# Optimization experiments

Hardware: AMD Instinct MI355X
Metric: run time of the kernel (lower is better)

## Reference

```python
"""Hybrid diffusion / flow-matching backbone trunk over latent tokens.

Each of DEPTH layers is one pre-RMSNorm, adaLN-modulated sub-layer with two parallel token mixers
that read the same normalised input through ONE combined input projection:
  A) grouped-query attention with per-head RMS-normalised q/k and 2-D axial rotary positions
     (bidirectional, 128-query blocks; latent queries see all latent keys plus all context keys
     in one softmax, context queries see only context keys),
  B) bidirectional real-gated linear recurrent unit (RG-LRU) after a centred width-4 depthwise
     convolution, one scan per direction with its own gates/decay; each latent scan starts from
     that direction's final context state.
Each branch is multiplied by a SiLU gate path, projected to D_MODEL, the branches are merged with
per-channel sigmoid gates from the input, then one output projection and a gated residual.
Context tokens are an un-noised prefix through the same weights, modulated by c_ctx instead of c.

Inputs: x (BATCH, SEQ, D_MODEL), c (BATCH, D_MODEL), ctx (BATCH, CTX_LEN, D_MODEL), c_ctx (D_MODEL,),
plus per-layer weights stacked along a leading DEPTH axis.
Output: latent stream (BATCH, SEQ, D_MODEL).
"""
import jax, jax.numpy as jnp
from jax import lax


D_MODEL = 1024
BATCH = 4
SEQ = 4096
DEPTH = 4

GRID_W = 64
CTX_LEN = 256
HEAD_DIM = 64
N_Q_HEADS = 16
N_KV_HEADS = 4
Q_PER_KV = N_Q_HEADS // N_KV_HEADS
D_ATTN = N_Q_HEADS * HEAD_DIM
D_KV = N_KV_HEADS * HEAD_DIM
D_LRU = D_MODEL
LRU_BLOCKS = 16
LRU_BLOCK = D_LRU // LRU_BLOCKS
CONV_W = 4
CONV_PAD_LEFT = 2
LRU_C = 8.0
ROPE_THETA = 10000.0
Q_BLOCK = 128
EPS = 1e-6
D_IN = 2 * D_ATTN + 2 * D_KV + 2 * D_LRU + 2 * D_MODEL


def rmsnorm(u, g):
    u32 = u.astype(jnp.float32)
    y = u32 * lax.rsqrt(jnp.mean(u32 * u32, axis=-1, keepdims=True) + EPS)
    return (y * g.astype(jnp.float32)).astype(u.dtype)


def modulation(cond, w_mod, b_mod):
    m = jax.nn.silu(cond) @ w_mod + b_mod
    shift, scale, gate = jnp.split(m, 3, axis=-1)
    if cond.ndim == 2:
        shift, scale, gate = shift[:, None, :], scale[:, None, :], gate[:, None, :]
    return shift, scale, gate


def split_proj(p):
    sizes = (D_ATTN, D_KV, D_KV, D_ATTN, D_LRU, D_LRU, 2 * D_MODEL)
    points = [sum(sizes[:i + 1]) for i in range(len(sizes) - 1)]
    return jnp.split(p, points, axis=-1)


def axial_rope(u, rows, cols):
    half = HEAD_DIM // 2
    quarter = half // 2
    freqs = ROPE_THETA ** (-jnp.arange(quarter, dtype=jnp.float32) / quarter)

    def rot(seg, pos):
        ang = pos.astype(jnp.float32)[:, None] * freqs
        cos = jnp.cos(ang)[None, :, None, :]
        sin = jnp.sin(ang)[None, :, None, :]
        s = seg.astype(jnp.float32)
        s1, s2 = s[..., :quarter], s[..., quarter:]
        return jnp.concatenate([s1 * cos - s2 * sin, s2 * cos + s1 * sin], axis=-1)

    out = jnp.concatenate([rot(u[..., :half], rows), rot(u[..., half:], cols)], axis=-1)
    return out.astype(u.dtype)


def gqa(q, k, v):
    s = jnp.einsum('bqkgd,bskd->bkgqs', q, k).astype(jnp.float32)
    p = jax.nn.softmax(s, axis=-1).astype(v.dtype)
    return jnp.einsum('bkgqs,bskd->bqkgd', p, v)


def latent_attention(q, k_all, v_all):
    B, n = q.shape[0], q.shape[1]
    nb = n // Q_BLOCK
    qb = q.reshape(B, nb, Q_BLOCK, N_KV_HEADS, Q_PER_KV, HEAD_DIM).swapaxes(0, 1)
    o = lax.map(lambda qblk: gqa(qblk, k_all, v_all), qb)
    return o.swapaxes(0, 1).reshape(B, n, D_ATTN)


def centred_conv(u, w, b):
    n = u.shape[1]
    up = jnp.pad(u, ((0, 0), (CONV_PAD_LEFT, CONV_W - 1 - CONV_PAD_LEFT), (0, 0)))
    out = up[:, 0:n] * w[0]
    for j in range(1, CONV_W):
        out = out + up[:, j:j + n] * w[j]
    return out + b


def block_diag(u, w):
    ub = u.reshape(u.shape[:-1] + (LRU_BLOCKS, LRU_BLOCK))
    return jnp.einsum('bnhi,hij->bnhj', ub, w).reshape(u.shape)


def lru_coeffs(u, w_gates, b_gates, lam):
    u32 = u.astype(jnp.float32)
    r = jax.nn.sigmoid(block_diag(u32, w_gates[0].astype(jnp.float32)) + b_gates[0].astype(jnp.float32))
    i = jax.nn.sigmoid(block_diag(u32, w_gates[1].astype(jnp.float32)) + b_gates[1].astype(jnp.float32))
    log_a = -LRU_C * r * jax.nn.softplus(-lam.astype(jnp.float32))
    a = jnp.exp(log_a)
    b = jnp.sqrt(-jnp.expm1(2.0 * log_a)) * (i * u32)
    return a, b


def _scan_combine(left, right):
    a1, b1 = left
    a2, b2 = right
    return a1 * a2, a2 * b1 + b2


def linear_scan(a, b, h0, reverse):
    if h0 is not None:
        idx = -1 if reverse else 0
        b = b.at[:, idx].add(a[:, idx] * h0)
    _, h = lax.associative_scan(_scan_combine, (a, b), reverse=reverse, axis=1)
    return h


def lru_branch(u_ctx, u_lat, conv_w, conv_b, w_gates, b_gates, lam, need_ctx):
    uc = centred_conv(u_ctx, conv_w, conv_b)
    ul = centred_conv(u_lat, conv_w, conv_b)
    h_ctx_dirs, h_lat_dirs = [], []
    for d, rev in enumerate((False, True)):
        a_c, b_c = lru_coeffs(uc, w_gates[d], b_gates[d], lam[d])
        h_c = linear_scan(a_c, b_c, None, rev)
        h_end = h_c[:, 0] if rev else h_c[:, -1]
        a_l, b_l = lru_coeffs(ul, w_gates[d], b_gates[d], lam[d])
        h_lat_dirs.append(linear_scan(a_l, b_l, h_end, rev))
        h_ctx_dirs.append(h_c)
    y_lat = (h_lat_dirs[0] + h_lat_dirs[1]).astype(u_lat.dtype)
    y_ctx = (h_ctx_dirs[0] + h_ctx_dirs[1]).astype(u_ctx.dtype) if need_ctx else None
    return y_ctx, y_lat


def merge_branches(o_attn, g_attn, o_lru, g_lru, g_merge, w_a_out, w_b_out, w_out):
    ya = (o_attn * jax.nn.silu(g_attn)) @ w_a_out
    yb = (o_lru * jax.nn.silu(g_lru)) @ w_b_out
    gma, gmb = jnp.split(g_merge, 2, axis=-1)
    return (jax.nn.sigmoid(gma) * ya + jax.nn.sigmoid(gmb) * yb) @ w_out


def setup_inputs(seed: int = 0) -> dict:
    key = jax.random.key(seed)
    ks = jax.random.split(key, 20)

    def nrm(k, shape, s):
        return jax.random.normal(k, shape, jnp.float32) * s

    a0 = jax.random.uniform(ks[14], (DEPTH, 2, D_LRU), jnp.float32, minval=0.9, maxval=0.999)
    return {
        "x": nrm(ks[0], (BATCH, SEQ, D_MODEL), 1.0),
        "c": nrm(ks[1], (BATCH, D_MODEL), 1.0),
        "ctx": nrm(ks[2], (BATCH, CTX_LEN, D_MODEL), 1.0),
        "c_ctx": nrm(ks[3], (D_MODEL,), 1.0),
        "norm_g": 1.0 + nrm(ks[4], (DEPTH, D_MODEL), 0.05),
        "w_mod": nrm(ks[5], (DEPTH, D_MODEL, 3 * D_MODEL), 0.5 * D_MODEL ** -0.5),
        "b_mod": nrm(ks[6], (DEPTH, 3 * D_MODEL), 0.01),
        "w_in": nrm(ks[7], (DEPTH, D_MODEL, D_IN), D_MODEL ** -0.5),
        "q_norm_g": 1.0 + nrm(ks[8], (DEPTH, HEAD_DIM), 0.05),
        "k_norm_g": 1.0 + nrm(ks[9], (DEPTH, HEAD_DIM), 0.05),
        "conv_w": nrm(ks[10], (DEPTH, CONV_W, D_LRU), CONV_W ** -0.5),
        "conv_b": nrm(ks[11], (DEPTH, D_LRU), 0.01),
        "lru_gate_w": nrm(ks[12], (DEPTH, 2, 2, LRU_BLOCKS, LRU_BLOCK, LRU_BLOCK), LRU_BLOCK ** -0.5),
        "lru_gate_b": nrm(ks[13], (DEPTH, 2, 2, D_LRU), 0.01),
        "lru_lambda": jnp.log(a0) - jnp.log1p(-a0),
        "w_a_out": nrm(ks[15], (DEPTH, D_ATTN, D_MODEL), D_ATTN ** -0.5),
        "w_b_out": nrm(ks[16], (DEPTH, D_LRU, D_MODEL), D_LRU ** -0.5),
        "w_out": nrm(ks[17], (DEPTH, D_MODEL, D_MODEL), D_MODEL ** -0.5),
    }


def reference(x, c, ctx, c_ctx, norm_g, w_mod, b_mod, w_in, q_norm_g, k_norm_g, conv_w, conv_b,
              lru_gate_w, lru_gate_b, lru_lambda, w_a_out, w_b_out, w_out):
    B, n, _ = x.shape
    L = ctx.shape[1]
    ROWS = n // GRID_W
    rows = jnp.broadcast_to(jnp.arange(ROWS)[:, None], (ROWS, GRID_W)).reshape(-1)
    cols = jnp.broadcast_to(jnp.arange(GRID_W)[None, :], (ROWS, GRID_W)).reshape(-1)
    scale = HEAD_DIM ** -0.5

    for l in range(DEPTH):
        need_ctx = l < DEPTH - 1
        sh_l, sc_l, gt_l = modulation(c, w_mod[l], b_mod[l])
        sh_c, sc_c, gt_c = modulation(c_ctx, w_mod[l], b_mod[l])
        h_lat = rmsnorm(x, norm_g[l]) * (1.0 + sc_l) + sh_l
        h_ctx = rmsnorm(ctx, norm_g[l]) * (1.0 + sc_c) + sh_c

        q_l, k_l, v_l, ga_l, u_l, gb_l, gm_l = split_proj(h_lat @ w_in[l])
        q_c, k_c, v_c, ga_c, u_c, gb_c, gm_c = split_proj(h_ctx @ w_in[l])

        q_l = axial_rope(rmsnorm(q_l.reshape(B, n, N_Q_HEADS, HEAD_DIM), q_norm_g[l]), rows, cols) * scale
        k_l = axial_rope(rmsnorm(k_l.reshape(B, n, N_KV_HEADS, HEAD_DIM), k_norm_g[l]), rows, cols)
        v_l = v_l.reshape(B, n, N_KV_HEADS, HEAD_DIM)
        k_c = rmsnorm(k_c.reshape(B, L, N_KV_HEADS, HEAD_DIM), k_norm_g[l])
        v_c = v_c.reshape(B, L, N_KV_HEADS, HEAD_DIM)
        k_all = jnp.concatenate([k_c, k_l], axis=1)
        v_all = jnp.concatenate([v_c, v_l], axis=1)
        o_lat = latent_attention(q_l, k_all, v_all)

        lru_c, lru_l = lru_branch(u_c, u_l, conv_w[l], conv_b[l], lru_gate_w[l], lru_gate_b[l],
                                  lru_lambda[l], need_ctx)

        x = x + gt_l * merge_branches(o_lat, ga_l, lru_l, gb_l, gm_l, w_a_out[l], w_b_out[l], w_out[l])

        if need_ctx:
            q_c = rmsnorm(q_c.reshape(B, L, N_Q_HEADS, HEAD_DIM), q_norm_g[l]) * scale
            o_ctx = gqa(q_c.reshape(B, L, N_KV_HEADS, Q_PER_KV, HEAD_DIM), k_c, v_c).reshape(B, L, D_ATTN)
            ctx = ctx + gt_c * merge_branches(o_ctx, ga_c, lru_c, gb_c, gm_c, w_a_out[l], w_b_out[l], w_out[l])

    return x
```

## Files before the change

kernel.hip:

```cpp
#include <hip/hip_runtime.h>
#include <hip/hip_cooperative_groups.h>
#include <stdint.h>
#include <stdio.h>
namespace cg = cooperative_groups;

#ifndef MULTI
#define MULTI 0
#endif

#ifndef DUPMASK
#define DUPMASK 0
#endif
#define DI __device__ __forceinline__
typedef unsigned short bf16_t;
typedef __attribute__((ext_vector_type(8))) short bf16x8;
typedef __attribute__((ext_vector_type(4))) short s16x4;
typedef __attribute__((ext_vector_type(4))) float f32x4;
typedef __attribute__((ext_vector_type(16))) float f32x16;

constexpr int DM = 1024;
constexpr int NBATCH = 4;
constexpr int SEQ = 4096;
constexpr int CTXL = 256;
constexpr int TOK = SEQ + CTXL;
// ... 640 lines not shown
  float loA[8], loB[8], hiA[8], hiB[8];
#pragma unroll
  for (int k = 0; k < 8; ++k) {
    float pA = __shfl_xor(cA[k], 32), pB = __shfl_xor(cB[k], 32);
    loA[k] = hh ? pA : cA[k]; loB[k] = hh ? pB : cB[k];
    hiA[k] = hh ? cA[k] : pA; hiB[k] = hh ? cB[k] : pB;
  }
  if (pass == 1) {
    float A = 1.f, B = 0.f;
    if (dir == 0) {
#pragma unroll
      for (int k = 0; k < 8; ++k) { B = loA[k] * B + loB[k]; A *= loA[k]; B = hiA[k] * B + hiB[k]; A *= hiA[k]; }
    } else {
#pragma unroll
      for (int k = 7; k >= 0; --k) { B = hiA[k] * B + hiB[k]; A *= hiA[k]; B = loA[k] * B + loB[k]; A *= loA[k]; }
    }
    if (hh == 0) {
      float2* ag = (float2*)p.agg + ((size_t)(b * 2 + dir) * NCHUNK + chunk) * 1024 + gch;
      *ag = float2{A, B};
    }
    __syncthreads();
    return;
  }
  float st[8];
  {
    float h = hin;
    if (dir == 0) {
#pragma unroll
      for (int k = 0; k < 8; ++k) {
        float s_lo = h; h = loA[k] * h + loB[k];
        float s_hi = h; h = hiA[k] * h + hiB[k];
        st[k] = hh ? s_hi : s_lo;
      }
    } else {
#pragma unroll
      for (int k = 7; k >= 0; --k) {
        float s_hi = h; h = hiA[k] * h + hiB[k];
        float s_lo = h; h = loA[k] * h + loB[k];
        st[k] = hh ? s_hi : s_lo;
      }
    }
  }
#pragma unroll
  for (int k = 0; k < 8; ++k) {
    const int T = k >> 2, g = k & 3;
    float h = st[k];
    if (dir == 0) {
#pragma unroll
      for (int e = 0; e < 4; ++e) { h = ar[T][4 * g + e] * h + ai[T][4 * g + e]; ar[T][4 * g + e] = h; }
    } else {
#pragma unroll
      for (int e = 3; e >= 0; --e) { h = ar[T][4 * g + e] * h + ai[T][4 * g + e]; ar[T][4 * g + e] = h; }
    }
  }
  if (dir == 0) {
#pragma unroll
    for (int T = 0; T < 2; ++T)
#pragma unroll
      for (int reg = 0; reg < 16; ++reg) {
        const int t = 32 * T + (reg & 3) + 8 * (reg >> 2) + 4 * hh;
        ybuf[t * 64 + jj] = ar[T][reg];
      }
  }
  __syncthreads();
  if (dir == 1) {
#pragma unroll
    for (int T = 0; T < 2; ++T)
#pragma unroll
      for (int reg = 0; reg < 16; ++reg) {
        const int t = 32 * T + (reg & 3) + 8 * (reg >> 2) + 4 * hh;
        ybuf[t * 64 + jj] += ar[T][reg];
      }
  }
  __syncthreads();
  {
    const int tok = tid >> 2, cg4 = tid & 3;
    bf16_t* gp = p.P + (rowbase + t0 + tok) * DIN + C_GB + blk * 64 + cg4 * 16;
    const float* yp = ybuf + tok * 64 + cg4 * 16;
#pragma unroll
    for (int hq = 0; hq < 2; ++hq) {
      uint4 g = *(const uint4*)(gp + 8 * hq);
      uint4 o;
      o.x = pack2(yp[8 * hq + 0] * silu(bflo(g.x)), yp[8 * hq + 1] * silu(bfhi(g.x)));
      o.y = pack2(yp[8 * hq + 2] * silu(bflo(g.y)), yp[8 * hq + 3] * silu(bfhi(g.y)));
      o.z = pack2(yp[8 * hq + 4] * silu(bflo(g.z)), yp[8 * hq + 5] * silu(bfhi(g.z)));
      o.w = pack2(yp[8 * hq + 6] * silu(bflo(g.w)), yp[8 * hq + 7] * silu(bfhi(g.w)));
      if (!dry) *(uint4*)(gp + 8 * hq) = o;
    }
  }
  __syncthreads();
}

DI void lru1_run(const Params& p, int l, int j0, int nb, int n_l, char* smem) {
  if (j0 >= n_l) return;
  float* ucf = (float*)smem;
  bf16_t* ucb = (bf16_t*)(smem + 16384);
  bf16_t* us = (bf16_t*)(smem + 25600);
  typedef unsigned u32x4 __attribute__((ext_vector_type(4)));
  const int tid = opaque_tid(), w = tid >> 6, lane = tid & 63, r = lane & 31, hh = lane >> 5;
  const int dir = w >> 1, chh = w & 1;
  const int jj = 32 * chh + r;
  const int blk = j0 & 15;
  const int gch = blk * 64 + jj;
  bf16x8 wbr[4], wbi[4];
  {
    const bf16_t* gw = p.Wg + (size_t)((dir * 2 + 0) * 16 + blk) * 4096 + jj * 64 + 8 * hh;
#pragma unroll
    for (int s = 0; s < 4; ++s) { wbr[s] = *(const bf16x8*)(gw + 16 * s); wbi[s] = *(const bf16x8*)(gw + 16 * 4096 + 16 * s); }
  }
  const float brr = p.gate_b[((l * 2 + dir) * 2 + 0) * 1024 + gch];
  const float bii = p.gate_b[((l * 2 + dir) * 2 + 1) * 1024 + gch];
  const float xl = -p.lam[(l * 2 + dir) * 1024 + gch];
  const float sp = fmaxf(xl, 0.f) + log1pf(expf(-fabsf(xl)));
  const int cch = tid & 63, tg = tid >> 6;
  const float* cw = p.conv_w + (size_t)l * 4 * 1024 + blk * 64 + cch;
  const float w0 = cw[0], w1 = cw[1024], w2 = cw[2048], w3 = cw[3072];
  const float cb = p.conv_b[l * 1024 + blk * 64 + cch];
  u32x4 pu0, pu1, pu2;
#define LRU_LOADU(J) { \
    const int rest_ = (J) >> 4; const int chunk_ = rest_ % NCHUNK, b_ = rest_ / NCHUNK; const int t0_ = chunk_ * 64; \
    const int lo_ = (t0_ < CTXL) ? 0 : CTXL, hi_ = (t0_ < CTXL) ? CTXL : TOK; \
    const bf16_t* ub_ = p.P + ((size_t)b_ * TOK) * DIN + C_U + blk * 64; \
    { const int c_ = tid; const int t_ = t0_ - 2 + (c_ >> 3); pu0 = u32x4{0u, 0u, 0u, 0u}; if (t_ >= lo_ && t_ < hi_) pu0 = *(const u32x4*)(ub_ + (size_t)t_ * DIN + (c_ & 7) * 8); } \
    { const int c_ = tid + 256; const int t_ = t0_ - 2 + (c_ >> 3); pu1 = u32x4{0u, 0u, 0u, 0u}; if (t_ >= lo_ && t_ < hi_) pu1 = *(const u32x4*)(ub_ + (size_t)t_ * DIN + (c_ & 7) * 8); } \
    { const int c_ = tid + 512; const int t_ = t0_ - 2 + (c_ >> 3); pu2 = u32x4{0u, 0u, 0u, 0u}; if (c_ < 536 && t_ >= lo_ && t_ < hi_) pu2 = *(const u32x4*)(ub_ + (size_t)t_ * DIN + (c_ & 7) * 8); } }
  LRU_LOADU(j0)
  for (int j = j0; j < n_l; j += nb) {
    const int rest = j >> 4;
    const int chunk = rest % NCHUNK, b = rest / NCHUNK;
    const int item_index = (b * NCHUNK + chunk) * 16 + blk;
    *(u32x4*)(us + (tid >> 3) * 64 + (tid & 7) * 8) = pu0;
    *(u32x4*)(us + ((tid + 256) >> 3) * 64 + (tid & 7) * 8) = pu1;
    if (tid + 512 < 536) *(u32x4*)(us + ((tid + 512) >> 3) * 64 + (tid & 7) * 8) = pu2;
    __syncthreads();
    if (j + nb < n_l) LRU_LOADU(j + nb)
    {
      float x0 = bf2f(us[(16 * tg + 0) * 64 + cch]), x1 = bf2f(us[(16 * tg + 1) * 64 + cch]), x2 = bf2f(us[(16 * tg + 2) * 64 + cch]);
#pragma unroll
      for (int i = 0; i < 16; ++i) {
        float x3 = bf2f(us[(16 * tg + i + 3) * 64 + cch]);
        float o = x0 * w0;
        o += x1 * w1; o += x2 * w2; o += x3 * w3; o += cb;
        const int tok = 16 * tg + i;
        ucf[tok * 64 + cch] = o;
        ucb[tok * 72 + cch] = (bf16_t)f2bf(o);
        x0 = x1; x1 = x2; x2 = x3;
      }
    }
    __syncthreads();
    f32x16 ar[2], ai[2];
#pragma unroll
    for (int T = 0; T < 2; ++T)
#pragma unroll
      for (int i = 0; i < 16; ++i) { ar[T][i] = 0.f; ai[T][i] = 0.f; }
#pragma unroll
    for (int s = 0; s < 4; ++s)
#pragma unroll
      for (int T = 0; T < 2; ++T) {
        bf16x8 a = *(const bf16x8*)(ucb + (32 * T + r) * 72 + 16 * s + 8 * hh);
        ar[T] = mfma32(a, wbr[s], ar[T]);
        ai[T] = mfma32(a, wbi[s], ai[T]);
      }
    bf16_t* labp = p.lab + (size_t)item_index * 16384 + dir * 8192 + jj * 64;
#pragma unroll
    for (int T = 0; T < 2; ++T)
#pragma unroll
      for (int half = 0; half < 2; ++half) {
        float lv[8], bv[8];
#pragma unroll
        for (int e = 0; e < 8; ++e) {
          const int reg = 8 * half + e;
          const int t = 32 * T + (reg & 3) + 8 * (reg >> 2) + 4 * hh;
          const float ucv = ucf[t * 64 + jj];
          const float rg = sigm(ar[T][reg] + brr);
          const float ig = sigm(ai[T][reg] + bii);
          const float la2 = (-8.f * 1.4426950408889634f) * rg * sp;
          const float a = __builtin_amdgcn_exp2f(la2);
          lv[e] = la2;
          bv[e] = __builtin_amdgcn_sqrtf(fmaxf(1.f - a * a, 0.f)) * (ig * ucv);
        }
        uint4 pl, pbv;
        pl.x = pack2(lv[0], lv[1]); pl.y = pack2(lv[2], lv[3]); pl.z = pack2(lv[4], lv[5]); pl.w = pack2(lv[6], lv[7]);
        pbv.x = pack2(bv[0], bv[1]); pbv.y = pack2(bv[2], bv[3]); pbv.z = pack2(bv[4], bv[5]); pbv.w = pack2(bv[6], bv[7]);
        {
          bf16_t* lp = labp + 32 * T + 16 * half + 4 * hh;
          *(uint2*)(lp) = uint2{pl.x, pl.y};
          *(uint2*)(lp + 8) = uint2{pl.z, pl.w};
          *(uint2*)(lp + 4096) = uint2{pbv.x, pbv.y};
          *(uint2*)(lp + 4096 + 8) = uint2{pbv.z, pbv.w};
        }
        ar[T][8 * half + 0] = __builtin_amdgcn_exp2f(bflo(pl.x)); ar[T][8 * half + 1] = __builtin_amdgcn_exp2f(bfhi(pl.x));
        ar[T][8 * half + 2] = __builtin_amdgcn_exp2f(bflo(pl.y)); ar[T][8 * half + 3] = __builtin_amdgcn_exp2f(bfhi(pl.y));
        ar[T][8 * half + 4] = __builtin_amdgcn_exp2f(bflo(pl.z)); ar[T][8 * half + 5] = __builtin_amdgcn_exp2f(bfhi(pl.z));
        ar[T][8 * half + 6] = __builtin_amdgcn_exp2f(bflo(pl.w)); ar[T][8 * half + 7] = __builtin_amdgcn_exp2f(bfhi(pl.w));
        ai[T][8 * half + 0] = bflo(pbv.x); ai[T][8 * half + 1] = bfhi(pbv.x); ai[T][8 * half + 2] = bflo(pbv.y); ai[T][8 * half + 3] = bfhi(pbv.y);
        ai[T][8 * half + 4] = bflo(pbv.z); ai[T][8 * half + 5] = bfhi(pbv.z); ai[T][8 * half + 6] = bflo(pbv.w); ai[T][8 * half + 7] = bfhi(pbv.w);
      }
    float cA[8], cB[8];
#pragma unroll
    for (int k = 0; k < 8; ++k) {
      const int T = k >> 2, g = k & 3;
      float A = 1.f, B = 0.f;
      if (dir == 0) {
#pragma unroll
        for (int e = 0; e < 4; ++e) { float a = ar[T][4 * g + e]; B = a * B + ai[T][4 * g + e]; A *= a; }
      } else {
#pragma unroll
        for (int e = 3; e >= 0; --e) { float a = ar[T][4 * g + e]; B = a * B + ai[T][4 * g + e]; A *= a; }
      }
      cA[k] = A; cB[k] = B;
    }
    float A = 1.f, B = 0.f;
    if (dir == 0) {
#pragma unroll
      for (int k = 0; k < 8; ++k) {
        const float pA = __shfl_xor(cA[k], 32), pB = __shfl_xor(cB[k], 32);
        const float loA = hh ? pA : cA[k], loB = hh ? pB : cB[k], hiA = hh ? cA[k] : pA, hiB = hh ? cB[k] : pB;
        B = loA * B + loB; A *= loA; B = hiA * B + hiB; A *= hiA;
      }
    } else {
#pragma unroll
      for (int k = 7; k >= 0; --k) {
        const float pA = __shfl_xor(cA[k], 32), pB = __shfl_xor(cB[k], 32);
        const float loA = hh ? pA : cA[k], loB = hh ? pB : cB[k], hiA = hh ? cA[k] : pA, hiB = hh ? cB[k] : pB;
        B = hiA * B + hiB; A *= hiA; B = loA * B + loB; A *= loA;
      }
    }
    if (hh == 0) {
      float2* ag = (float2*)p.agg + ((size_t)(b * 2 + dir) * NCHUNK + chunk) * 1024 + gch;
      *ag = float2{A, B};
    }
    __syncthreads();
  }
#undef LRU_LOADU
}

DI void lru2_wave(const Params& p, int wi, bool last, bool dry) {
  const int lane = opaque_tid() & 63;
  const int blk = wi & 15, rest = wi >> 4;
  const int chunk = rest % NCHUNK, b = rest / NCHUNK;
  if (last && chunk < 4) return;
  const int gch = blk * 64 + lane;
  const float2* ag0 = (const float2*)p.agg + ((size_t)(b * 2 + 0) * NCHUNK) * 1024 + gch;
  const float2* ag1 = (const float2*)p.agg + ((size_t)(b * 2 + 1) * NCHUNK) * 1024 + gch;
  float hf = fold_range(ag0, 0, chunk, 1, 0.f);
  float hr = 0.f;
  if (chunk < 4) {
    hr = fold_range(ag1, 3, 3 - chunk, -1, hr);
  } else {
    hr = fold_range(ag1, 3, 4, -1, hr);
    hr = fold_range(ag1, NCHUNK - 1, NCHUNK - 1 - chunk, -1, hr);
  }
  const bf16_t* lp = p.lab + (size_t)wi * 16384 + lane * 64;
  float y[64];
  {
    uint4 la[8], bb[8];
#pragma unroll
    for (int q = 0; q < 8; ++q) { la[q] = *(const uint4*)(lp + q * 8); bb[q] = *(const uint4*)(lp + 4096 + q * 8); }
    float h = hf;
#pragma unroll
    for (int q = 0; q < 8; ++q) {
      h = __builtin_amdgcn_exp2f(bflo(la[q].x)) * h + bflo(bb[q].x); y[8 * q + 0] = h;
      h = __builtin_amdgcn_exp2f(bfhi(la[q].x)) * h + bfhi(bb[q].x); y[8 * q + 1] = h;
      h = __builtin_amdgcn_exp2f(bflo(la[q].y)) * h + bflo(bb[q].y); y[8 * q + 2] = h;
      h = __builtin_amdgcn_exp2f(bfhi(la[q].y)) * h + bfhi(bb[q].y); y[8 * q + 3] = h;
      h = __builtin_amdgcn_exp2f(bflo(la[q].z)) * h + bflo(bb[q].z); y[8 * q + 4] = h;
      h = __builtin_amdgcn_exp2f(bfhi(la[q].z)) * h + bfhi(bb[q].z); y[8 * q + 5] = h;
      h = __builtin_amdgcn_exp2f(bflo(la[q].w)) * h + bflo(bb[q].w); y[8 * q + 6] = h;
      h = __builtin_amdgcn_exp2f(bfhi(la[q].w)) * h + bfhi(bb[q].w); y[8 * q + 7] = h;
    }
  }
  {
    uint4 la[8], bb[8];
#pragma unroll
    for (int q = 0; q < 8; ++q) { la[q] = *(const uint4*)(lp + 8192 + q * 8); bb[q] = *(const uint4*)(lp + 8192 + 4096 + q * 8); }
    float h = hr;
#pragma unroll
    for (int q = 7; q >= 0; --q) {
      h = __builtin_amdgcn_exp2f(bfhi(la[q].w)) * h + bfhi(bb[q].w); y[8 * q + 7] += h;
      h = __builtin_amdgcn_exp2f(bflo(la[q].w)) * h + bflo(bb[q].w); y[8 * q + 6] += h;
      h = __builtin_amdgcn_exp2f(bfhi(la[q].z)) * h + bfhi(bb[q].z); y[8 * q + 5] += h;
      h = __builtin_amdgcn_exp2f(bflo(la[q].z)) * h + bflo(bb[q].z); y[8 * q + 4] += h;
      h = __builtin_amdgcn_exp2f(bfhi(la[q].y)) * h + bfhi(bb[q].y); y[8 * q + 3] += h;
      h = __builtin_amdgcn_exp2f(bflo(la[q].y)) * h + bflo(bb[q].y); y[8 * q + 2] += h;
      h = __builtin_amdgcn_exp2f(bfhi(la[q].x)) * h + bfhi(bb[q].x); y[8 * q + 1] += h;
      h = __builtin_amdgcn_exp2f(bflo(la[q].x)) * h + bflo(bb[q].x); y[8 * q + 0] += h;
    }
  }
  bf16_t* gp = p.P + ((size_t)b * TOK + (size_t)chunk * 64) * DIN + C_GB + blk * 64 + lane;
#pragma unroll
  for (int t0 = 0; t0 < 64; t0 += 16) {
    bf16_t g[16];
#pragma unroll
    for (int i = 0; i < 16; ++i) g[i] = gp[(size_t)(t0 + i) * DIN];
#pragma unroll
    for (int i = 0; i < 16; ++i) {
      const float o = y[t0 + i] * silu(bf2f(g[i]));
      if (!dry) gp[(size_t)(t0 + i) * DIN] = (bf16_t)f2bf(o);
    }
  }
}

template <bool FAST>
DI void attn_item_t(const Params& p, int b, int hq, int qt0, int nkeys, char* smem, bool dry, bool primed, bf16x8 (&qf)[4],
                    int nb_, int nhq, int nqt0) {
  typedef bf16_t (*kv_t)[64][72];
  kv_t Ks = (kv_t)smem;
  kv_t Vs = (kv_t)(smem + 2 * 64 * 72 * 2);
  const int tid = opaque_tid(), w = tid >> 6, lane = tid & 63, r = lane & 31, hh = lane >> 5;
  const int kvh = hq >> 2;
  const size_t rowbase = (size_t)b * TOK;
  const size_t mq = rowbase + qt0 + 32 * w + r;
  bf16_t* prow = p.P + mq * DIN;
  const int lr = tid >> 3, lc = tid & 7;
  const bf16_t* kptr = p.P + (rowbase + lr) * DIN + C_K + kvh * 64 + lc * 8;
  const bf16_t* vptr = p.P + (rowbase + kvh * 16 + (lr >> 2)) * DIN + C_V + (lr & 3) * 64 + lc * 8;
  const bool hasnext = nhq >= 0;
  const size_t nrowbase = (size_t)(hasnext ? nb_ : b) * TOK;
  const int nkvh = (hasnext ? nhq : hq) >> 2;
  const bf16_t* nkptr = p.P + (nrowbase + lr) * DIN + C_K + nkvh * 64 + lc * 8;
  const bf16_t* nvptr = p.P + (nrowbase + nkvh * 16 + (lr >> 2)) * DIN + C_V + (lr & 3) * 64 + lc * 8;
  const bf16_t* nqptr = p.P + (nrowbase + (hasnext ? nqt0 : qt0) + 32 * w + r) * DIN + C_Q + (hasnext ? nhq : hq) * 64 + 8 * hh;
  bf16x8 qfn[4];
#pragma unroll
  for (int s = 0; s < 4; ++s) qfn[s] = qf[s];
  uint4 rk0, rk1, rv0, rv1;
  if (!primed) {
#pragma unroll
    for (int s = 0; s < 4; ++s) qf[s] = *(const bf16x8*)(prow + C_Q + hq * 64 + 16 * s + 8 * hh);
    rk0 = *(const uint4*)(kptr); rk1 = *(const uint4*)(kptr + (size_t)32 * DIN);
    rv0 = *(const uint4*)(vptr); rv1 = *(const uint4*)(vptr + (size_t)8 * DIN);
    *(uint4*)&Ks[0][lr][lc * 8] = rk0; *(uint4*)&Ks[0][lr + 32][lc * 8] = rk1;
    *(uint4*)&Vs[0][lr][lc * 8] = rv0; *(uint4*)&Vs[0][lr + 32][lc * 8] = rv1;
    __syncthreads();
  }
  f32x16 negm;
#pragma unroll
  for (int i = 0; i < 16; ++i) negm[i] = 0.f;
  if (!FAST) {
    f32x16 s0, s1;
#pragma unroll
    for (int i = 0; i < 16; ++i) { s0[i] = 0.f; s1[i] = 0.f; }
#pragma unroll
    for (int s = 0; s < 4; ++s) {
      bf16x8 a0 = *(const bf16x8*)&Ks[0][r][16 * s + 8 * hh];
      bf16x8 a1 = *(const bf16x8*)&Ks[0][32 + r][16 * s + 8 * hh];
      s0 = mfma32(a0, qf[s], s0);
      s1 = mfma32(a1, qf[s], s1);
    }
    float mx = fmaxf(s0[0], s1[0]);
#pragma unroll
    for (int i = 1; i < 16; ++i) mx = fmaxf(fmaxf(mx, s0[i]), s1[i]);
    mx = fmaxf(mx, __shfl_xor(mx, 32));
#pragma unroll
    for (int i = 0; i < 16; ++i) negm[i] = -mx;
  }
  float lrun = 0.f;
  f32x16 o0, o1;
#pragma unroll
  for (int i = 0; i < 16; ++i) { o0[i] = 0.f; o1[i] = 0.f; }
  const int ntile = nkeys >> 6;
  for (int t = 0; t < ntile; ++t) {
    const int cur = t & 1;
    if (t + 1 < ntile) {
      const size_t ko = (size_t)(t + 1) * 64 * DIN;
      rk0 = *(const uint4*)(kptr + ko); rk1 = *(const uint4*)(kptr + ko + (size_t)32 * DIN);
      rv0 = *(const uint4*)(vptr + ko); rv1 = *(const uint4*)(vptr + ko + (size_t)8 * DIN);
    } else if (hasnext) {
      rk0 = *(const uint4*)(nkptr); rk1 = *(const uint4*)(nkptr + (size_t)32 * DIN);
      rv0 = *(const uint4*)(nvptr); rv1 = *(const uint4*)(nvptr + (size_t)8 * DIN);
#pragma unroll
      for (int s = 0; s < 4; ++s) qfn[s] = *(const bf16x8*)(nqptr + 16 * s);
    }
    f32x16 s0, s1;
    __builtin_amdgcn_s_setprio(1);
    {
      bf16x8 a0 = *(const bf16x8*)&Ks[cur][r][8 * hh];
      bf16x8 a1 = *(const bf16x8*)&Ks[cur][32 + r][8 * hh];
      if (FAST) {
        f32x16 z;
#pragma unroll
        for (int i = 0; i < 16; ++i) z[i] = 0.f;
        s0 = mfma32(a0, qf[0], z);
        s1 = mfma32(a1, qf[0], z);
      } else {
        s0 = mfma32(a0, qf[0], negm);
        s1 = mfma32(a1, qf[0], negm);
      }
    }
#pragma unroll
    for (int s = 1; s < 4; ++s) {
      bf16x8 a0 = *(const bf16x8*)&Ks[cur][r][16 * s + 8 * hh];
      bf16x8 a1 = *(const bf16x8*)&Ks[cur][32 + r][16 * s + 8 * hh];
      s0 = mfma32(a0, qf[s], s0);
      s1 = mfma32(a1, qf[s], s1);
    }
    __builtin_amdgcn_s_setprio(0);
    float mx = 0.f;
    if (!FAST) {
      mx = fmaxf(s0[0], s1[0]);
#pragma unroll
      for (int i = 1; i < 16; ++i) mx = fmaxf(fmaxf(mx, s0[i]), s1[i]);
    }
    float rs0 = 0.f, rs1 = 0.f;
#pragma unroll
    for (int i = 0; i < 16; ++i) { s0[i] = __builtin_amdgcn_exp2f(s0[i]); rs0 += s0[i]; }
#pragma unroll
    for (int i = 0; i < 16; ++i) { s1[i] = __builtin_amdgcn_exp2f(s1[i]); rs1 += s1[i]; }
    lrun += rs0 + rs1;
    bf16x8 pb[2][2];
#pragma unroll
    for (int s = 0; s < 2; ++s) {
      unsigned u0 = pack2(s0[8 * s + 0], s0[8 * s + 1]), u1 = pack2(s0[8 * s + 2], s0[8 * s + 3]);
      unsigned u2 = pack2(s0[8 * s + 4], s0[8 * s + 5]), u3 = pack2(s0[8 * s + 6], s0[8 * s + 7]);
      uint4 uu = uint4{u0, u1, u2, u3};
      pb[0][s] = __builtin_bit_cast(bf16x8, uu);
      unsigned w0 = pack2(s1[8 * s + 0], s1[8 * s + 1]), w1 = pack2(s1[8 * s + 2], s1[8 * s + 3]);
      unsigned w2 = pack2(s1[8 * s + 4], s1[8 * s + 5]), w3 = pack2(s1[8 * s + 6], s1[8 * s + 7]);
      uint4 ww = uint4{w0, w1, w2, w3};
      pb[1][s] = __builtin_bit_cast(bf16x8, ww);
    }
#pragma unroll
    for (int kh = 0; kh < 2; ++kh)
#pragma unroll
      for (int s = 0; s < 2; ++s) {
        const int kc = 32 * kh + 16 * s + 8 * hh;
        bf16x8 va0 = *(const bf16x8*)&Vs[cur][r][kc];
        bf16x8 va1 = *(const bf16x8*)&Vs[cur][32 + r][kc];
        o0 = mfma32(va0, pb[kh][s], o0);
        o1 = mfma32(va1, pb[kh][s], o1);
      }
    if (!FAST && __builtin_amdgcn_ballot_w64(mx > 12.f) != 0ull) {
      const float mxp = fmaxf(mx, __shfl_xor(mx, 32));
      const float shift = mxp > 12.f ? mxp : 0.f;
      const float f = __builtin_amdgcn_exp2f(-shift);
      lrun *= f;
#pragma unroll
      for (int i = 0; i < 16; ++i) { o0[i] *= f; o1[i] *= f; negm[i] -= shift; }
    }
    if (t + 1 < ntile || hasnext) {
      *(uint4*)&Ks[cur ^ 1][lr][lc * 8] = rk0; *(uint4*)&Ks[cur ^ 1][lr + 32][lc * 8] = rk1;
      *(uint4*)&Vs[cur ^ 1][lr][lc * 8] = rv0; *(uint4*)&Vs[cur ^ 1][lr + 32][lc * 8] = rv1;
    }
    __syncthreads();
  }
  const float ltot = lrun + __shfl_xor(lrun, 32);
  const float inv = 1.f / ltot;
#pragma unroll
  for (int dh = 0; dh < 2; ++dh)
#pragma unroll
    for (int g = 0; g < 4; ++g) {
      const int d0 = 32 * dh + 8 * g + 4 * hh;
      uint2 gau = *(const uint2*)(prow + C_GA + hq * 64 + d0);
      float v0 = (dh ? o1[4 * g + 0] : o0[4 * g + 0]) * inv * silu(bflo(gau.x));
      float v1 = (dh ? o1[4 * g + 1] : o0[4 * g + 1]) * inv * silu(bfhi(gau.x));
      float v2 = (dh ? o1[4 * g + 2] : o0[4 * g + 2]) * inv * silu(bflo(gau.y));
      float v3 = (dh ? o1[4 * g + 3] : o0[4 * g + 3]) * inv * silu(bfhi(gau.y));
      uint2 o; o.x = pack2(v0, v1); o.y = pack2(v2, v3);
      if (!dry) *(uint2*)(prow + C_Q + hq * 64 + d0) = o;
    }
#pragma unroll
  for (int s = 0; s < 4; ++s) qf[s] = qfn[s];
}

DI void attn_item(const Params& p, int l, int b, int hq, int qt0, int nkeys, char* smem, bool dry, bool primed, bf16x8 (&qf)[4],
                  int nb_, int nhq, int nqt0) {
  const int lane = opaque_tid() & 63;
  float gq = fabsf(p.q_norm_g[l * 64 + lane]), gk = fabsf(p.k_norm_g[l * 64 + lane]);
#pragma unroll
  for (int off = 32; off >= 1; off >>= 1) { gq = fmaxf(gq, __shfl_xor(gq, off)); gk = fmaxf(gk, __shfl_xor(gk, off)); }
  const float bound = 64.f * 0.125f * 1.4426950408889634f * gq * gk * 1.01f;
  if (__builtin_amdgcn_readfirstlane(bound < 60.f ? 1 : 0)) attn_item_t<true>(p, b, hq, qt0, nkeys, smem, dry, primed, qf, nb_, nhq, nqt0);
  else attn_item_t<false>(p, b, hq, qt0, nkeys, smem, dry, primed, qf, nb_, nhq, nqt0);
}

#define XB_TMO      128
#define XB_XCNT(j)  (256  + 64 * (j))
#define XB_XSUB(j)  (1280 + 64 * (j))
#define XB_XGEN(j)  (2304 + 64 * (j))
#define XB_TOP      3328
#define XB_TOPGEN   3392
#define XCD_BAR_WORDS 3456
#define XB_SPIN_CAP (1u << 20)
#define LAS __attribute__((address_space(3)))
DI unsigned xb_ld(unsigned* p) { return __hip_atomic_load(p, __ATOMIC_RELAXED, __HIP_MEMORY_SCOPE_AGENT); }
DI unsigned xb_add(unsigned* p, unsigned v) { return __hip_atomic_fetch_add(p, v, __ATOMIC_RELAXED, __HIP_MEMORY_SCOPE_AGENT); }
DI unsigned xb_xcc_id() { return (unsigned)__builtin_amdgcn_s_getreg((3 << 11) | 20) & 0xFu; }
#define XB_SPIN(cond, bar) do { unsigned _sp = 0; while (cond) { __builtin_amdgcn_s_sleep(1); \
    if ((++_sp & 255u) == 0u) { if (xb_ld(&(bar)[XB_TMO])) break; if (_sp > XB_SPIN_CAP) { atomicAdd(&(bar)[XB_TMO], 1u); break; } } } } while (0)
struct XcdBarrier { unsigned* bar; unsigned x; volatile LAS unsigned* st; };
DI XcdBarrier xcd_barrier_post(unsigned* bar, volatile LAS unsigned* st) {
  XcdBarrier b; b.bar = bar; b.x = xb_xcc_id(); b.st = st;
  if (threadIdx.x == 0) (void)xb_add(&bar[XB_XCNT(b.x)], 1u);
  return b;
}
DI void xcd_barrier_complete(unsigned* bar, unsigned x, unsigned& nloc, unsigned& nx) {
  const unsigned G = gridDim.x * gridDim.y * gridDim.z;
  unsigned sum, cnt, mine, sp = 0u;
  for (;;) {
    sum = 0u; cnt = 0u; mine = 0u;
#pragma unroll
    for (unsigned j = 0; j < 16; ++j) { const unsigned c = xb_ld(&bar[XB_XCNT(j)]); sum += c; cnt += (c > 0u) ? 1u : 0u; mine = (j == x) ? c : mine; }
    if (sum == G) break;
    __builtin_amdgcn_s_sleep(1);
    if ((++sp & 255u) == 0u) { if (xb_ld(&bar[XB_TMO])) break; if (sp > XB_SPIN_CAP) { atomicAdd(&bar[XB_TMO], 1u); break; } }
  }
  nloc = mine > 0u ? mine : 1u; nx = cnt > 0u ? cnt : 1u;
}
DI void xcd_barrier(const XcdBarrier& b) {
  asm volatile("s_waitcnt vmcnt(0)" ::: "memory");
  __syncthreads();
  if (threadIdx.x == 0) {
    unsigned* bar = b.bar;
    __builtin_amdgcn_s_waitcnt(0);
    unsigned nloc = b.st[0], nx = b.st[1];
    if (nloc == 0u) { xcd_barrier_complete(bar, b.x, nloc, nx); b.st[0] = nloc; b.st[1] = nx; }
    const unsigned old = xb_add(&bar[XB_XSUB(b.x)], 1u);
    const unsigned gen = old / nloc;
    if (old + 1u == (gen + 1u) * nloc) {
      __builtin_amdgcn_fence(__ATOMIC_RELEASE, "agent");
      asm volatile("s_waitcnt vmcnt(0)" ::: "memory");
      const unsigned og = xb_add(&bar[XB_TOP], 1u);
      const unsigned tg = og / nx;
      if (og + 1u == (tg + 1u) * nx) xb_add(&bar[XB_TOPGEN], 1u);
      else XB_SPIN(xb_ld(&bar[XB_TOPGEN]) == tg, bar);
      __builtin_amdgcn_fence(__ATOMIC_ACQUIRE, "agent");
      xb_add(&bar[XB_XGEN(b.x)], 1u);
      asm volatile("s_waitcnt vmcnt(0)" ::: "memory");
    } else {
      XB_SPIN(xb_ld(&bar[XB_XGEN(b.x)]) == gen, bar);
      __builtin_amdgcn_fence(__ATOMIC_ACQUIRE, "agent");
      asm volatile("s_waitcnt vmcnt(0)" ::: "memory");
    }
  }
  __syncthreads();
}

DI void run_phase(const Params& p, int ph, char* smem, bool dry, int sel) {
  const int bid = blockIdx.x, nb = gridDim.x;
  if (ph == 0) {
    for (int it = bid; it < 769; it += nb) {
      if (it < 768) mod_partial_item(p, it, smem); else rope_item(p);
    }
    return;
  }
  if (ph == 1) {
    for (int it = bid; it < 240; it += nb) mod_reduce_item(p, it);
    return;
  }
  const int l = (ph - 2) / 6, k = (ph - 2) % 6;
  const bool last = (l == 3);
  if (k == 0) {
    const int n_tr = 16 * 104, n_g = 64;
    const int n_items = n_tr + n_g + MALL / 4;
    int it = bid;
    for (; it < n_tr + n_g; it += nb) {
      if (it < n_tr) {
        int rt = it & 15, ct = it >> 4;
        transpose_tile(p.w_in + (size_t)l * 1024 * DIN, 1024, DIN, p.Wt_in, HP, rt * 64, ct * 64, smem);
      } else {
        int mat = it - n_tr;
        transpose_tile(p.gate_w + (size_t)l * 262144 + (size_t)mat * 4096, 64, 64, p.Wg + (size_t)mat * 4096, 64, 0, 0, smem);
      }
    }
    norm_run(p, l, it - n_tr - n_g, nb, n_items - n_tr - n_g);
  } else if (k == 1) {
    if ((nb & 7) == 0) {
      const int xcd = bid & 7, rm = xcd >> 1, rn = xcd & 1;
      const int jstep = nb >> 3;
      int j = bid >> 3;
#define G1_ITEM(JJ, OUT) { int mi_, ni_; \
        if ((JJ) < 34 * 24) { const int ch_ = (JJ) / 272, rr_ = (JJ) % 272; mi_ = rr_ >> 3; ni_ = ch_ * 8 + (rr_ & 7); } \
        else { const int rr_ = (JJ) - 34 * 24; mi_ = rr_ >> 1; ni_ = 24 + (rr_ & 1); } \
        OUT = (34 * rm + mi_) * 52 + 26 * rn + ni_; }
      bool primed = false;
      for (; j < 34 * 26; j += jstep) {
        int item, nitem = -1;
        G1_ITEM(j, item)
        if (j + jstep < 34 * 26) G1_ITEM(j + jstep, nitem)
        g1_tile(p, item, smem, primed, nitem);
        primed = nitem >= 0;
      }
#undef G1_ITEM
    } else {
      for (int it = bid; it < 136 * 52; it += nb) g1_tile(p, it, smem);
    }
  } else if (k == 2) {
    const int n_v = MALL / 64, n_q = n_v + MALL / 32, n_l = NBATCH * NCHUNK * 16, n_t = 3 * 256;
    if ((nb & 15) == 0 && sel == 0) {
      int it = bid;
      for (; it < n_q; it += nb) {
        if (it < n_v) vt_item(p, it, smem, dry); else qk_item(p, l, it - n_v, dry);
      }
      lru1_run(p, l, it - n_q, nb, n_l, smem);
      while (it < n_q + n_l) it += nb;
      for (; it < n_q + n_l + n_t; it += nb) {
        int j = it - n_q - n_l;
        int which = j >> 8, tt = j & 255;
        const float* src = (which == 0 ? p.w_a : (which == 1 ? p.w_b : p.w_o)) + (size_t)l * 1024 * 1024;
        transpose_tile(src, 1024, 1024, p.Wt_abo + (size_t)which * 1024 * HP, HP, (tt & 15) * 64, (tt >> 4) * 64, smem);
      }
    } else {
    for (int it = bid; it < n_q + n_l + n_t; it += nb) {
      if (sel == 1 && !(it >= n_q && it < n_q + n_l)) continue;
      if (sel == 2 && (it >= n_q && it < n_q + n_l)) continue;
      if (it < n_v) {
        vt_item(p, it, smem, dry);
      } else if (it < n_q) {
        qk_item(p, l, it - n_v, dry);
      } else if (it < n_q + n_l) {
        int j = it - n_q;
        int blk = j & 15, rest = j >> 4;
        lru_item(p, l, rest / NCHUNK, rest % NCHUNK, blk, 1, smem, dry);
      } else {
        int j = it - n_q - n_l;
        int which = j >> 8, tt = j & 255;
        const float* src = (which == 0 ? p.w_a : (which == 1 ? p.w_b : p.w_o)) + (size_t)l * 1024 * 1024;
        transpose_tile(src, 1024, 1024, p.Wt_abo + (size_t)which * 1024 * HP, HP, (tt & 15) * 64, (tt >> 4) * 64, smem);
      }
    }
    }
  } else if (k == 3) {
    const int n_al = 2048, n_ac = last ? 0 : 128, n_l = NBATCH * NCHUNK * 16;
    const bool lru_first = bid >= (nb >> 1);
    for (int stage = 0; stage < 2; ++stage) {
      const bool do_lru = (stage == 0) == lru_first;
      if (do_lru) {
        if (sel == 2) continue;
        for (int j = bid; j < (n_l >> 2); j += nb) lru2_wave(p, j * 4 + (opaque_tid() >> 6), last, dry);
      } else {
        if (sel == 1) continue;
#define ATT_DECODE(IT, B_, HQ_, QT0_, NK_) { \
          if ((IT) < n_al) { const int x_ = (IT) & 7, j_ = (IT) >> 3; const int pair_ = 2 * x_ + (j_ >> 7), idx_ = j_ & 127; \
            B_ = pair_ >> 2; HQ_ = (pair_ & 3) * 4 + (idx_ & 3); QT0_ = CTXL + (idx_ >> 2) * 128; NK_ = TOK; } \
          else { const int j_ = (IT) - n_al; B_ = j_ >> 5; HQ_ = (j_ >> 1) & 15; QT0_ = (j_ & 1) * 128; NK_ = CTXL; } }
        bool primed = false;
        bf16x8 qf[4];
#pragma unroll
        for (int s = 0; s < 4; ++s) qf[s] = bf16x8{0, 0, 0, 0, 0, 0, 0, 0};
        for (int it = bid; it < n_al + n_ac; it += nb) {
          int b, hq, qt0, nk, b2 = 0, hq2 = -1, qt02 = 0, nk2 = 0;
          ATT_DECODE(it, b, hq, qt0, nk)
          if (it + nb < n_al + n_ac) ATT_DECODE(it + nb, b2, hq2, qt02, nk2)
          (void)nk2;
          attn_item(p, l, b, hq, qt0, nk, smem, dry, primed, qf, b2, hq2, qt02);
          primed = hq2 >= 0;
        }
#undef ATT_DECODE
      }
    }
  } else {
    const int n_mt = last ? 128 : 136;
    if ((nb & 7) == 0) {
      const int xcd = bid & 7, mpx = n_mt >> 3;
      const int jstep = nb >> 3;
      bool primed = false;
      for (int j = bid >> 3; j < mpx * 8; j += jstep) {
        const int mi = xcd * mpx + (j >> 3), nt = j & 7;
        const int mt = last ? ((mi >> 5) * 34 + 2 + (mi & 31)) : mi;
        int nmt = -1, nnt = 0;
        if (j + jstep < mpx * 8) {
          const int mi2 = xcd * mpx + ((j + jstep) >> 3);
          nnt = (j + jstep) & 7;
          nmt = last ? ((mi2 >> 5) * 34 + 2 + (mi2 & 31)) : mi2;
        }
        if (k == 4) g2_tile(p, mt, nt, smem, dry, primed, nmt, nnt); else g3_tile(p, l, mt, nt, smem, dry, primed, nmt, nnt);
        primed = nmt >= 0;
      }
    } else {
      for (int it = bid; it < n_mt * 8; it += nb) {
        int mi = it >> 3, nt = it & 7;
        int mt = last ? ((mi >> 5) * 34 + 2 + (mi & 31)) : mi;
        if (k == 4) g2_tile(p, mt, nt, smem, dry); else g3_tile(p, l, mt, nt, smem, dry);
      }
    }
  }
}

__global__ void __launch_bounds__(256, 2) mega(Params p, int ph_begin, int ph_end, int coop, int dupmask) {
  extern __shared__ __attribute__((aligned(16))) char smem[];
  __shared__ uint4 xb_words;
  XcdBarrier xb;
  xb.bar = p.bar; xb.x = 0u; xb.st = (volatile LAS unsigned*)&xb_words;
  if (coop) {
    if (threadIdx.x == 0) xb_words = make_uint4(0u, 0u, 0u, 0u);
    __syncthreads();
    xb = xcd_barrier_post(p.bar, (volatile LAS unsigned*)&xb_words);
  }
  for (int ph = ph_begin; ph < ph_end; ++ph) {
    if (DUPMASK != 0 && dupmask) {
      const int kk = ph >= 2 ? (ph - 2) % 6 : 7;
      if ((dupmask >> kk) & 1) { run_phase(p, ph, smem, (dupmask & 0x100) != 0, (dupmask >> 9) & 3); if (coop == 1) xcd_barrier(xb); }
    }
    run_phase(p, ph, smem, false, 0);
    if (ph + 1 < ph_end) {
      if (coop == 1) xcd_barrier(xb);
      else if (coop == 2) cg::this_grid().sync();
    }
  }
}

extern "C" void kernel_launch(void* const* d_in, const int* in_sizes, int n_in, void* d_out, int out_size, void* d_ws,
                              size_t ws_size, hipStream_t stream) {
  Params p{};
  p.x = (const float*)d_in[0]; p.c = (const float*)d_in[1]; p.ctx = (const float*)d_in[2]; p.c_ctx = (const float*)d_in[3];
  p.norm_g = (const float*)d_in[4]; p.w_mod = (const float*)d_in[5]; p.b_mod = (const float*)d_in[6]; p.w_in = (const float*)d_in[7];
  p.q_norm_g = (const float*)d_in[8]; p.k_norm_g = (const float*)d_in[9]; p.conv_w = (const float*)d_in[10];
  p.conv_b = (const float*)d_in[11]; p.gate_w = (const float*)d_in[12]; p.gate_b = (const float*)d_in[13];
  p.lam = (const float*)d_in[14]; p.w_a = (const float*)d_in[15]; p.w_b = (const float*)d_in[16]; p.w_o = (const float*)d_in[17];
  p.out = (float*)d_out;
  char* ws = (char*)d_ws;
  size_t off = 0;
  p.P = (bf16_t*)(ws + off); off += (size_t)MALL * DIN * 2;
  p.Hs = (bf16_t*)(ws + off); p.agg = (float*)(ws + off); off += (size_t)MALL * HP * 2;
  p.Wt_in = (bf16_t*)(ws + off); p.Wt_abo = (bf16_t*)(ws + off); off += (size_t)DIN * HP * 2;
  p.Xctx = (float*)(ws + off); off += (size_t)NBATCH * CTXL * DM * 4;
  p.mod = (float*)(ws + off); off += (size_t)4 * 5 * 3072 * 4;
  p.rope = (float*)(ws + off); off += (size_t)64 * 16 * 2 * 4;
  p.bar = (unsigned*)(ws + off); off += (size_t)XCD_BAR_WORDS * 4;
  p.Wg = (bf16_t*)(ws + off); off += (size_t)262144 * 2;
  p.modp = (float*)(ws + off); off += (size_t)16 * 61440 * 4;
  p.lab = (bf16_t*)(ws + off); off += (size_t)NBATCH * NCHUNK * 16 * 32768;
  if (off > ws_size) { fprintf(stderr, "workspace too small: need %zu have %zu\n", off, ws_size); return; }

  static int grid_blocks = 0;
  if (!grid_blocks) {
    int dev = 0, cus = 0, per_cu = 0;
    hipGetDevice(&dev);
    hipDeviceGetAttribute(&cus, hipDeviceAttributeMultiprocessorCount, dev);
    hipFuncSetAttribute((const void*)mega, hipFuncAttributeMaxDynamicSharedMemorySize, SMEM_BYTES);
    hipOccupancyMaxActiveBlocksPerMultiprocessor(&per_cu, mega, 256, SMEM_BYTES);
    if (per_cu < 1) per_cu = 1;
    if (per_cu > 2) per_cu = 2;
    grid_blocks = cus * per_cu;
  }
#if MULTI
  for (int ph = 0; ph < NPH; ++ph) {
    hipLaunchKernelGGL(mega, dim3(grid_blocks), dim3(256), SMEM_BYTES, stream, p, ph, ph + 1, 0, 0);
  }
#else
  hipMemsetAsync(p.bar, 0, (size_t)XCD_BAR_WORDS * 4, stream);
  int b0 = 0, e0 = NPH, coop = 1, dupmask = DUPMASK;
  void* args[] = {&p, &b0, &e0, &coop, &dupmask};
  hipError_t e = hipLaunchCooperativeKernel((const void*)mega, dim3(grid_blocks), dim3(256), args, SMEM_BYTES, stream);
  if (e != hipSuccess) fprintf(stderr, "cooperative launch failed: %s (grid %d)\n", hipGetErrorString(e), grid_blocks);
#endif
}
```

Measured before the change: 4.663 ms.

## Drop cross-item attention prefetch and stagger LRU/qk ordering in stage two

Removes the software pipelining that prefetched the next attention work item's first K/V tile and Q fragment during the last tile of the current item. Each item now loads its own Q and first K/V tile and synchronises before starting. Separately, in stage 2 half of the blocks run the LRU pass before the vt/qk items instead of after, so the two kinds of work overlap across blocks. The first part reduces register pressure and control complexity but gives up latency hiding between items, while the second aims to balance memory and compute phases across the machine.

```diff
diff --git a/kernel.hip b/kernel.hip
--- a/kernel.hip
+++ b/kernel.hip
@@ -966,8 +966,7 @@
 }
 
 template <bool FAST>
-DI void attn_item_t(const Params& p, int b, int hq, int qt0, int nkeys, char* smem, bool dry, bool primed, bf16x8 (&qf)[4],
-                    int nb_, int nhq, int nqt0) {
+DI void attn_item_t(const Params& p, int b, int hq, int qt0, int nkeys, char* smem, bool dry) {
   typedef bf16_t (*kv_t)[64][72];
   kv_t Ks = (kv_t)smem;
   kv_t Vs = (kv_t)(smem + 2 * 64 * 72 * 2);
@@ -976,28 +975,18 @@
   const size_t rowbase = (size_t)b * TOK;
   const size_t mq = rowbase + qt0 + 32 * w + r;
   bf16_t* prow = p.P + mq * DIN;
+  bf16x8 qf[4];
+#pragma unroll
+  for (int s = 0; s < 4; ++s) qf[s] = *(const bf16x8*)(prow + C_Q + hq * 64 + 16 * s + 8 * hh);
   const int lr = tid >> 3, lc = tid & 7;
   const bf16_t* kptr = p.P + (rowbase + lr) * DIN + C_K + kvh * 64 + lc * 8;
   const bf16_t* vptr = p.P + (rowbase + kvh * 16 + (lr >> 2)) * DIN + C_V + (lr & 3) * 64 + lc * 8;
-  const bool hasnext = nhq >= 0;
-  const size_t nrowbase = (size_t)(hasnext ? nb_ : b) * TOK;
-  const int nkvh = (hasnext ? nhq : hq) >> 2;
-  const bf16_t* nkptr = p.P + (nrowbase + lr) * DIN + C_K + nkvh * 64 + lc * 8;
-  const bf16_t* nvptr = p.P + (nrowbase + nkvh * 16 + (lr >> 2)) * DIN + C_V + (lr & 3) * 64 + lc * 8;
-  const bf16_t* nqptr = p.P + (nrowbase + (hasnext ? nqt0 : qt0) + 32 * w + r) * DIN + C_Q + (hasnext ? nhq : hq) * 64 + 8 * hh;
-  bf16x8 qfn[4];
-#pragma unroll
-  for (int s = 0; s < 4; ++s) qfn[s] = qf[s];
   uint4 rk0, rk1, rv0, rv1;
-  if (!primed) {
-#pragma unroll
-    for (int s = 0; s < 4; ++s) qf[s] = *(const bf16x8*)(prow + C_Q + hq * 64 + 16 * s + 8 * hh);
-    rk0 = *(const uint4*)(kptr); rk1 = *(const uint4*)(kptr + (size_t)32 * DIN);
-    rv0 = *(const uint4*)(vptr); rv1 = *(const uint4*)(vptr + (size_t)8 * DIN);
-    *(uint4*)&Ks[0][lr][lc * 8] = rk0; *(uint4*)&Ks[0][lr + 32][lc * 8] = rk1;
-    *(uint4*)&Vs[0][lr][lc * 8] = rv0; *(uint4*)&Vs[0][lr + 32][lc * 8] = rv1;
-    __syncthreads();
-  }
+  rk0 = *(const uint4*)(kptr); rk1 = *(const uint4*)(kptr + (size_t)32 * DIN);
+  rv0 = *(const uint4*)(vptr); rv1 = *(const uint4*)(vptr + (size_t)8 * DIN);
+  *(uint4*)&Ks[0][lr][lc * 8] = rk0; *(uint4*)&Ks[0][lr + 32][lc * 8] = rk1;
+  *(uint4*)&Vs[0][lr][lc * 8] = rv0; *(uint4*)&Vs[0][lr + 32][lc * 8] = rv1;
+  __syncthreads();
   f32x16 negm;
 #pragma unroll
   for (int i = 0; i < 16; ++i) negm[i] = 0.f;
@@ -1030,11 +1019,6 @@
       const size_t ko = (size_t)(t + 1) * 64 * DIN;
       rk0 = *(const uint4*)(kptr + ko); rk1 = *(const uint4*)(kptr + ko + (size_t)32 * DIN);
       rv0 = *(const uint4*)(vptr + ko); rv1 = *(const uint4*)(vptr + ko + (size_t)8 * DIN);
-    } else if (hasnext) {
-      rk0 = *(const uint4*)(nkptr); rk1 = *(const uint4*)(nkptr + (size_t)32 * DIN);
-      rv0 = *(const uint4*)(nvptr); rv1 = *(const uint4*)(nvptr + (size_t)8 * DIN);
-#pragma unroll
-      for (int s = 0; s < 4; ++s) qfn[s] = *(const bf16x8*)(nqptr + 16 * s);
     }
     f32x16 s0, s1;
     __builtin_amdgcn_s_setprio(1);
@@ -1102,7 +1086,7 @@
 #pragma unroll
       for (int i = 0; i < 16; ++i) { o0[i] *= f; o1[i] *= f; negm[i] -= shift; }
     }
-    if (t + 1 < ntile || hasnext) {
+    if (t + 1 < ntile) {
       *(uint4*)&Ks[cur ^ 1][lr][lc * 8] = rk0; *(uint4*)&Ks[cur ^ 1][lr + 32][lc * 8] = rk1;
       *(uint4*)&Vs[cur ^ 1][lr][lc * 8] = rv0; *(uint4*)&Vs[cur ^ 1][lr + 32][lc * 8] = rv1;
     }
@@ -1123,19 +1107,17 @@
       uint2 o; o.x = pack2(v0, v1); o.y = pack2(v2, v3);
       if (!dry) *(uint2*)(prow + C_Q + hq * 64 + d0) = o;
     }
-#pragma unroll
-  for (int s = 0; s < 4; ++s) qf[s] = qfn[s];
-}
-
-DI void attn_item(const Params& p, int l, int b, int hq, int qt0, int nkeys, char* smem, bool dry, bool primed, bf16x8 (&qf)[4],
-                  int nb_, int nhq, int nqt0) {
+}
+
+
+DI void attn_item(const Params& p, int l, int b, int hq, int qt0, int nkeys, char* smem, bool dry) {
   const int lane = opaque_tid() & 63;
   float gq = fabsf(p.q_norm_g[l * 64 + lane]), gk = fabsf(p.k_norm_g[l * 64 + lane]);
 #pragma unroll
   for (int off = 32; off >= 1; off >>= 1) { gq = fmaxf(gq, __shfl_xor(gq, off)); gk = fmaxf(gk, __shfl_xor(gk, off)); }
   const float bound = 64.f * 0.125f * 1.4426950408889634f * gq * gk * 1.01f;
-  if (__builtin_amdgcn_readfirstlane(bound < 60.f ? 1 : 0)) attn_item_t<true>(p, b, hq, qt0, nkeys, smem, dry, primed, qf, nb_, nhq, nqt0);
-  else attn_item_t<false>(p, b, hq, qt0, nkeys, smem, dry, primed, qf, nb_, nhq, nqt0);
+  if (__builtin_amdgcn_readfirstlane(bound < 60.f ? 1 : 0)) attn_item_t<true>(p, b, hq, qt0, nkeys, smem, dry);
+  else attn_item_t<false>(p, b, hq, qt0, nkeys, smem, dry);
 }
 
 #define XB_TMO      128
@@ -1252,11 +1234,14 @@
   } else if (k == 2) {
     const int n_v = MALL / 64, n_q = n_v + MALL / 32, n_l = NBATCH * NCHUNK * 16, n_t = 3 * 256;
     if ((nb & 15) == 0 && sel == 0) {
-      int it = bid;
-      for (; it < n_q; it += nb) {
-        if (it < n_v) vt_item(p, it, smem, dry); else qk_item(p, l, it - n_v, dry);
-      }
-      lru1_run(p, l, it - n_q, nb, n_l, smem);
+      const int it_q = bid + ((n_q - bid + nb - 1) / nb) * nb;
+      const bool lru_first = bid >= (nb >> 1);
+      if (lru_first) lru1_run(p, l, it_q - n_q, nb, n_l, smem);
+      for (int i2 = bid; i2 < n_q; i2 += nb) {
+        if (i2 < n_v) vt_item(p, i2, smem, dry); else qk_item(p, l, i2 - n_v, dry);
+      }
+      if (!lru_first) lru1_run(p, l, it_q - n_q, nb, n_l, smem);
+      int it = it_q;
       while (it < n_q + n_l) it += nb;
       for (; it < n_q + n_l + n_t; it += nb) {
         int j = it - n_q - n_l;
@@ -1294,23 +1279,19 @@
         for (int j = bid; j < (n_l >> 2); j += nb) lru2_wave(p, j * 4 + (opaque_tid() >> 6), last, dry);
       } else {
         if (sel == 1) continue;
-#define ATT_DECODE(IT, B_, HQ_, QT0_, NK_) { \
-          if ((IT) < n_al) { const int x_ = (IT) & 7, j_ = (IT) >> 3; const int pair_ = 2 * x_ + (j_ >> 7), idx_ = j_ & 127; \
-            B_ = pair_ >> 2; HQ_ = (pair_ & 3) * 4 + (idx_ & 3); QT0_ = CTXL + (idx_ >> 2) * 128; NK_ = TOK; } \
-          else { const int j_ = (IT) - n_al; B_ = j_ >> 5; HQ_ = (j_ >> 1) & 15; QT0_ = (j_ & 1) * 128; NK_ = CTXL; } }
-        bool primed = false;
-        bf16x8 qf[4];
-#pragma unroll
-        for (int s = 0; s < 4; ++s) qf[s] = bf16x8{0, 0, 0, 0, 0, 0, 0, 0};
         for (int it = bid; it < n_al + n_ac; it += nb) {
-          int b, hq, qt0, nk, b2 = 0, hq2 = -1, qt02 = 0, nk2 = 0;
-          ATT_DECODE(it, b, hq, qt0, nk)
-          if (it + nb < n_al + n_ac) ATT_DECODE(it + nb, b2, hq2, qt02, nk2)
-          (void)nk2;
-          attn_item(p, l, b, hq, qt0, nk, smem, dry, primed, qf, b2, hq2, qt02);
-          primed = hq2 >= 0;
+          if (it < n_al) {
+            int x = it & 7, j = it >> 3;
+            int pair = 2 * x + (j >> 7);
+            int idx = j & 127;
+            int b = pair >> 2, kvh = pair & 3, g = idx & 3, qb = idx >> 2;
+            attn_item(p, l, b, kvh * 4 + g, CTXL + qb * 128, TOK, smem, dry);
+          } else {
+            int j = it - n_al;
+            int qb = j & 1, hq = (j >> 1) & 15, b = j >> 5;
+            attn_item(p, l, b, hq, qb * 128, CTXL, smem, dry);
+          }
         }
-#undef ATT_DECODE
       }
     }
   } else {
```

Result: no change. 4.638 ms (-0.5%).
